# Optimization experiments

Hardware: AMD Instinct MI355X
Metric: run time of the kernel (lower is better)

The kernel has to match this reference:

```python
"""Hybrid bidirectional encoder trunk: DEPTH interleaved layers, adaLN-conditioned.

Layer i uses token mixer (i mod 4):
  0: multi-scale centred pooling mixer (PoolFormer style, windows 2/4/8/16 per channel group)
  1: differential attention (Diff-Transformer) with partial rotary (first quarter, theta=5e5)
  2: grouped-query attention with per-head q/k RMSNorm and 2-D axial rotary over a GRID_W-wide token grid
  3: short gated convolution mixer (LFM2 style), centred depthwise width-3 conv
Each layer: x += 1/2 * gate * SwiGLU(mod(norm(x)));  x += gate * Mixer(mod(norm(x)));  x += 1/2 * gate * SwiGLU(mod(norm(x)))
with mod(h) = h * (1 + scale) + shift, and shift/scale/gate from the per-sequence condition c.
Final RMSNorm.

Inputs:  x (BATCH, SEQ, D_MODEL) float32, c (BATCH, D_MODEL) float32, plus weights.
Output:  (BATCH, SEQ, D_MODEL).
"""
import math
import jax, jax.numpy as jnp
from jax import lax

D_MODEL = 1024
BATCH = 2
SEQ = 16384
DEPTH = 4

N_MIXERS = 4
D_FF = 2816
N_MOD = 9
EPS = 1e-6
Q_BLOCK = 128
GRID_W = 64

POOL_WINDOWS = (2, 4, 8, 16)
N_POOL = len(POOL_WINDOWS)
POOL_GROUP = D_MODEL // N_POOL

DIFF_HEADS = 8
DIFF_HEAD_DIM = D_MODEL // DIFF_HEADS // 2
DIFF_V_DIM = 2 * DIFF_HEAD_DIM
ROPE_THETA = 500000.0
ROT_DIM = DIFF_HEAD_DIM // 4

GQA_HEADS = 8
GQA_KV_HEADS = 2
GQA_HEAD_DIM = D_MODEL // GQA_HEADS
GQA_GROUP = GQA_HEADS // GQA_KV_HEADS
GQA_Q_DIM = GQA_HEADS * GQA_HEAD_DIM
GQA_KV_DIM = GQA_KV_HEADS * GQA_HEAD_DIM
AXIAL_THETA = 10000.0
AXIAL_DIM = GQA_HEAD_DIM // 2

CONV_WIDTH = 3


def rms_norm(x, g):
    xf = x.astype(jnp.float32)
    y = xf * lax.rsqrt(jnp.mean(xf * xf, axis=-1, keepdims=True) + EPS)
    return (y * g.astype(jnp.float32)).astype(x.dtype)


def modulate(h, shift, scale):
    return h * (1 + scale) + shift


def swiglu(h, w_gu, w_down):
    g, u = jnp.split(h @ w_gu, 2, axis=-1)
    return (jax.nn.silu(g) * u) @ w_down


def rope_tables(pos, dim, theta):
    inv = 1.0 / (theta ** (jnp.arange(0, dim, 2, dtype=jnp.float32) / dim))
    ang = pos.astype(jnp.float32)[:, None] * inv[None, :]
    return jnp.cos(ang), jnp.sin(ang)


def rope(x, cos, sin):
    half = x.shape[-1] // 2
    xf = x.astype(jnp.float32)
    x1, x2 = xf[..., :half], xf[..., half:]
    c = cos[None, :, None, :]
    s = sin[None, :, None, :]
    return jnp.concatenate([x1 * c - x2 * s, x2 * c + x1 * s], axis=-1).astype(x.dtype)


def sweep_query_blocks(fn, q):
    b, s = q.shape[:2]
    nblk = s // Q_BLOCK
    qb = jnp.moveaxis(q.reshape((b, nblk, Q_BLOCK) + q.shape[2:]), 1, 0)
    out = jnp.moveaxis(lax.map(fn, qb), 0, 1)
    return out.reshape((b, s) + out.shape[3:])


def pool_mixer(h, pool_w, pool_scale):
    b, s, d = h.shape
    cs = jnp.concatenate([jnp.zeros((b, 1, d), jnp.float32),
                          jnp.cumsum(h.astype(jnp.float32), axis=1)], axis=1)
    t = jnp.arange(s)
    diffs = []
    for g, win in enumerate(POOL_WINDOWS):
        lo = jnp.clip(t - win // 2, 0, s)
        hi = jnp.clip(t + win // 2, 0, s)
        csg = cs[..., g * POOL_GROUP:(g + 1) * POOL_GROUP]
        mean = (jnp.take(csg, hi, axis=1) - jnp.take(csg, lo, axis=1)) / (hi - lo).astype(jnp.float32)[None, :, None]
        diffs.append(mean.astype(h.dtype) - h[..., g * POOL_GROUP:(g + 1) * POOL_GROUP])
    dgrp = jnp.stack(diffs, axis=2)
    y = jnp.einsum('bsgc,gce->bsge', dgrp, pool_w).reshape(b, s, d)
    return y * pool_scale


def diff_attention(h, w_qkv, lam, subln_g, w_o, cos, sin, layer_idx):
    b, s, d = h.shape
    q, k, v = jnp.split(h @ w_qkv, 3, axis=-1)
    q = q.reshape(b, s, 2 * DIFF_HEADS, DIFF_HEAD_DIM)
    k = k.reshape(b, s, 2 * DIFF_HEADS, DIFF_HEAD_DIM)
    v = v.reshape(b, s, DIFF_HEADS, DIFF_V_DIM)
    q = jnp.concatenate([rope(q[..., :ROT_DIM], cos, sin), q[..., ROT_DIM:]], axis=-1)
    k = jnp.concatenate([rope(k[..., :ROT_DIM], cos, sin), k[..., ROT_DIM:]], axis=-1)
    q = (q * DIFF_HEAD_DIM ** -0.5).reshape(b, s, DIFF_HEADS, 2, DIFF_HEAD_DIM)
    k = k.reshape(b, s, DIFF_HEADS, 2, DIFF_HEAD_DIM)
    lam_init = 0.8 - 0.6 * math.exp(-0.3 * layer_idx)
    lf = lam.astype(jnp.float32)
    lam_full = jnp.exp(jnp.sum(lf[0] * lf[1])) - jnp.exp(jnp.sum(lf[2] * lf[3])) + lam_init

    def block(qb):
        sc = jnp.einsum('bqhcd,bkhcd->bhcqk', qb, k, preferred_element_type=jnp.float32)
        p = jax.nn.softmax(sc, axis=-1)
        a = p[:, :, 0] - lam_full * p[:, :, 1]
        return jnp.einsum('bhqk,bkhe->bqhe', a.astype(v.dtype), v)

    o = sweep_query_blocks(block, q)
    o = rms_norm(o, subln_g) * (1 - lam_init)
    return o.reshape(b, s, d) @ w_o


def gqa_axial_attention(h, w_qkv, q_norm_g, k_norm_g, w_o, cos_r, sin_r, cos_c, sin_c):
    b, s, d = h.shape
    qkv = h @ w_qkv
    q = qkv[..., :GQA_Q_DIM].reshape(b, s, GQA_HEADS, GQA_HEAD_DIM)
    k = qkv[..., GQA_Q_DIM:GQA_Q_DIM + GQA_KV_DIM].reshape(b, s, GQA_KV_HEADS, GQA_HEAD_DIM)
    v = qkv[..., GQA_Q_DIM + GQA_KV_DIM:].reshape(b, s, GQA_KV_HEADS, GQA_HEAD_DIM)
    q = rms_norm(q, q_norm_g)
    k = rms_norm(k, k_norm_g)

    def axial(t):
        return jnp.concatenate([rope(t[..., :AXIAL_DIM], cos_r, sin_r),
                                rope(t[..., AXIAL_DIM:], cos_c, sin_c)], axis=-1)

    q = (axial(q) * GQA_HEAD_DIM ** -0.5).reshape(b, s, GQA_KV_HEADS, GQA_GROUP, GQA_HEAD_DIM)
    k = axial(k)

    def block(qb):
        sc = jnp.einsum('bqgrd,bkgd->bgrqk', qb, k, preferred_element_type=jnp.float32)
        p = jax.nn.softmax(sc, axis=-1)
        return jnp.einsum('bgrqk,bkgd->bqgrd', p.astype(v.dtype), v)

    o = sweep_query_blocks(block, q)
    return o.reshape(b, s, d) @ w_o


def short_conv_mixer(h, w_in, w_conv, w_out):
    d = h.shape[-1]
    gb, gc, u = jnp.split(h @ w_in, 3, axis=-1)
    z = gc * u
    zc = lax.conv_general_dilated(z, w_conv[:, None, :], window_strides=(1,),
                                  padding=[((CONV_WIDTH - 1) // 2, (CONV_WIDTH - 1) // 2)],
                                  dimension_numbers=('NWC', 'WIO', 'NWC'),
                                  feature_group_count=d)
    return (gb * zc) @ w_out


def setup_inputs(seed: int = 0) -> dict:
    key = jax.random.key(seed)
    ks = jax.random.split(key, 24)

    def nrm(k, shape, scale):
        return jax.random.normal(k, shape, jnp.float32) * scale

    D = D_MODEL
    return {
        "x": nrm(ks[0], (BATCH, SEQ, D), 1.0),
        "c": nrm(ks[1], (BATCH, D), 1.0),
        "mod_w": nrm(ks[2], (DEPTH, D, N_MOD * D), 0.5 * D ** -0.5),
        "mod_b": nrm(ks[3], (DEPTH, N_MOD * D), 0.02),
        "norm_g": 1.0 + nrm(ks[4], (DEPTH, 3, D), 0.1),
        "ffn_w_gu": nrm(ks[5], (DEPTH, 2, D, 2 * D_FF), D ** -0.5),
        "ffn_w_down": nrm(ks[6], (DEPTH, 2, D_FF, D), D_FF ** -0.5),
        "pool_w": nrm(ks[7], (N_POOL, POOL_GROUP, POOL_GROUP), POOL_GROUP ** -0.5),
        "pool_scale": 1.0 + nrm(ks[8], (D,), 0.1),
        "diff_w_qkv": nrm(ks[9], (D, 3 * D), D ** -0.5),
        "diff_lambda": nrm(ks[10], (4, DIFF_HEAD_DIM), 0.1),
        "diff_subln_g": 1.0 + nrm(ks[11], (DIFF_V_DIM,), 0.1),
        "diff_w_o": nrm(ks[12], (D, D), D ** -0.5),
        "gqa_w_qkv": nrm(ks[13], (D, GQA_Q_DIM + 2 * GQA_KV_DIM), D ** -0.5),
        "gqa_q_norm_g": 1.0 + nrm(ks[14], (GQA_HEAD_DIM,), 0.1),
        "gqa_k_norm_g": 1.0 + nrm(ks[15], (GQA_HEAD_DIM,), 0.1),
        "gqa_w_o": nrm(ks[16], (D, D), D ** -0.5),
        "conv_w_in": nrm(ks[17], (D, 3 * D), D ** -0.5),
        "conv_w": nrm(ks[18], (CONV_WIDTH, D), CONV_WIDTH ** -0.5),
        "conv_w_out": nrm(ks[19], (D, D), D ** -0.5),
        "final_g": 1.0 + nrm(ks[20], (D,), 0.1),
    }


def reference(x, c, mod_w, mod_b, norm_g, ffn_w_gu, ffn_w_down, pool_w, pool_scale,
              diff_w_qkv, diff_lambda, diff_subln_g, diff_w_o,
              gqa_w_qkv, gqa_q_norm_g, gqa_k_norm_g, gqa_w_o,
              conv_w_in, conv_w, conv_w_out, final_g):
    s = x.shape[1]
    t = jnp.arange(s)
    cos1, sin1 = rope_tables(t, ROT_DIM, ROPE_THETA)
    rows = s // GRID_W
    row_pos = jnp.broadcast_to(jnp.arange(rows)[:, None], (rows, GRID_W)).reshape(-1)
    col_pos = jnp.broadcast_to(jnp.arange(GRID_W)[None, :], (rows, GRID_W)).reshape(-1)
    cos_r, sin_r = rope_tables(row_pos, AXIAL_DIM, AXIAL_THETA)
    cos_c, sin_c = rope_tables(col_pos, AXIAL_DIM, AXIAL_THETA)

    c_act = jax.nn.silu(c)
    for i in range(DEPTH):
        mod = (c_act @ mod_w[i] + mod_b[i])[:, None, :]
        sh0, sc0, g0, sh1, sc1, g1, sh2, sc2, g2 = jnp.split(mod, N_MOD, axis=-1)

        h = modulate(rms_norm(x, norm_g[i, 0]), sh0, sc0)
        x = x + 0.5 * g0 * swiglu(h, ffn_w_gu[i, 0], ffn_w_down[i, 0])

        h = modulate(rms_norm(x, norm_g[i, 1]), sh1, sc1)
        kind = i % N_MIXERS
        if kind == 0:
            y = pool_mixer(h, pool_w, pool_scale)
        elif kind == 1:
            y = diff_attention(h, diff_w_qkv, diff_lambda, diff_subln_g, diff_w_o, cos1, sin1, i)
        elif kind == 2:
            y = gqa_axial_attention(h, gqa_w_qkv, gqa_q_norm_g, gqa_k_norm_g, gqa_w_o,
                                    cos_r, sin_r, cos_c, sin_c)
        else:
            y = short_conv_mixer(h, conv_w_in, conv_w, conv_w_out)
        x = x + g1 * y

        h = modulate(rms_norm(x, norm_g[i, 2]), sh2, sc2)
        x = x + 0.5 * g2 * swiglu(h, ffn_w_gu[i, 1], ffn_w_down[i, 1])

    return rms_norm(x, final_g)
```

## Files before the change

### kernel.hip

```cpp
#include <hip/hip_runtime.h>
#include <hip/hip_bf16.h>
#include <hip/hip_cooperative_groups.h>
#include <cstdio>
#include <cstdint>
namespace cg = cooperative_groups;

#ifndef MK_ONE_LAUNCH
#define MK_ONE_LAUNCH 1
#endif

constexpr int D = 1024, BATCH = 2, SEQ = 16384, M = BATCH * SEQ, DEPTH = 4, DFF = 2816, NMOD = 9;
constexpr float EPS = 1e-6f;
constexpr float LAM_INIT = 0.35550906759096934f;
constexpr int NWAVES = 8, NTHR = 512;

__constant__ float INV1[8] = {1.000000000e+00f, 1.939227581e-01f, 3.760603070e-02f, 7.292665076e-03f, 1.414213446e-03f, 2.742481884e-04f, 5.318296462e-05f, 1.031338525e-05f};
__constant__ float INV2[32] = {1.000000000e+00f, 7.498942018e-01f, 5.623413324e-01f, 4.216965139e-01f, 3.162277639e-01f, 2.371373922e-01f, 1.778279394e-01f, 1.333521456e-01f, 1.000000015e-01f, 7.498941571e-02f, 5.623412877e-02f, 4.216964915e-02f, 3.162277862e-02f, 2.371373586e-02f, 1.778279431e-02f, 1.333521493e-02f, 9.999999776e-03f, 7.498942316e-03f, 5.623413250e-03f, 4.216964822e-03f, 3.162277862e-03f, 2.371373819e-03f, 1.778279431e-03f, 1.333521446e-03f, 1.000000047e-03f, 7.498941850e-04f, 5.623413017e-04f, 4.216965463e-04f, 3.162277862e-04f, 2.371373848e-04f, 1.778279402e-04f, 1.333521504e-04f};

constexpr size_t MiB = 1u << 20;
constexpr size_t WS_MODV  = 0;
constexpr size_t WS_ROPE1 = 1 * MiB;
constexpr size_t WS_AXR   = 2 * MiB;
constexpr size_t WS_AXC   = 2 * MiB + 65536;
constexpr size_t WS_BAR   = 3 * MiB;
// ... 407 lines not shown
  float m_reg = -1e30f, l_reg = 0; f32x16 o[4] = {}; bf16x8 qr[DQK / 16];
  const bf16_t* Qw = Qb + (long)(wid * QBLK + r32) * LDQ + hi * 8;
#pragma unroll
  for (int d0 = 0; d0 < DQK / 16; ++d0) qr[d0] = *reinterpret_cast<const bf16x8*>(Qw + d0 * 16);
  const int sr = tid >> 4, sc = (tid & 15) * 8, vst0 = v_st(sr, sc), vst1 = v_st(32 + sr, sc);
  const int kr64 = tid >> 3, kc64 = (tid & 7) * 8;
  const int vb0 = (int)(uintptr_t)V_lds + v_rd_base(lane);
  struct { bf16x8 vs0, vs1, ks0, ks1; } sr_[2];
#define SLOAD(i, k0) do { sr_[i].vs0 = *reinterpret_cast<const bf16x8*>(&Vh[(long)((k0) + sr) * LDV + sc]); sr_[i].vs1 = *reinterpret_cast<const bf16x8*>(&Vh[(long)((k0) + 32 + sr) * LDV + sc]); \
    if constexpr (DQK == 128) { sr_[i].ks0 = *reinterpret_cast<const bf16x8*>(&Kh[(long)((k0) + sr) * LDK + sc]); sr_[i].ks1 = *reinterpret_cast<const bf16x8*>(&Kh[(long)((k0) + 32 + sr) * LDK + sc]); } \
    else { sr_[i].ks0 = *reinterpret_cast<const bf16x8*>(&Kh[(long)((k0) + kr64) * LDK + kc64]); } } while (0)
#define SWRITE(b, i) do { *(bf16x8*)(V_lds + (b) * SHM_V + vst0) = sr_[i].vs0; *(bf16x8*)(V_lds + (b) * SHM_V + vst1) = sr_[i].vs1; \
    if constexpr (DQK == 128) { *(bf16x8*)(K_lds + (b) * SHM_K + kswz<128>(sr, sc * 2)) = sr_[i].ks0; *(bf16x8*)(K_lds + (b) * SHM_K + kswz<128>(32 + sr, sc * 2)) = sr_[i].ks1; } \
    else { *(bf16x8*)(K_lds + (b) * SHM_K + kswz<64>(kr64, kc64 * 2)) = sr_[i].ks0; } } while (0)
#define SWAIT() do { if constexpr (DQK == 128) asm volatile("s_waitcnt vmcnt(4)" ::: "memory"); else asm volatile("s_waitcnt vmcnt(3)" ::: "memory"); } while (0)
#define RESC(a) do { if (__any((a) < 1.f)) { if (hi == 0) al_l[r32] = (a); asm volatile("s_waitcnt lgkmcnt(0)" ::: "memory"); \
    _Pragma("unroll") for (int d = 0; d < 4; ++d) _Pragma("unroll") for (int r = 0; r < 16; ++r) o[d][r] *= al_l[crow(r, hi)]; } } while (0)
  f32x16 pA0, pA1, pB0, pB1; float mnA, mnB, alA, alB; bf16x8 pa0, pa1, pa2, pa3; const int NT = seq / KVBLK;
  constexpr int SE = 0, SO = 1;
  SLOAD(SE, 0); asm volatile("s_waitcnt vmcnt(0)" ::: "memory"); SWRITE(0, SE); __syncthreads();
  qkt<DQK>(pA0, pA1, K_lds, qr, r32, hi); partialSM<DQK>(pA0, pA1, m_reg, mnA, alA);
  SLOAD(SO, KVBLK); if (2 < NT) SLOAD(SE, 2 * KVBLK);
  SWAIT(); SWRITE(1, SO); __syncthreads();
  for (int j = 1; j + 1 < NT; j += 2) {
    SBAR(); qkt<DQK>(pB0, pB1, K_lds + SHM_K, qr, r32, hi);
    finishSM(pA0, pA1, alA, l_reg, pa0, pa1, pa2, pa3); SBAR();
    SLOAD(SO, (j + 2) * KVBLK); SBAR();
    pv_d0(o, vb0, pa0, pa1, pa2, pa3); partialSM<DQK>(pB0, pB1, m_reg, mnB, alB);
    __syncthreads(); SWAIT(); SWRITE(0, SE);
    RESC(alB); __syncthreads();
    SBAR(); qkt<DQK>(pA0, pA1, K_lds, qr, r32, hi);
    finishSM(pB0, pB1, alB, l_reg, pa0, pa1, pa2, pa3); SBAR();
    if (j + 3 < NT) SLOAD(SE, (j + 3) * KVBLK); SBAR();
    pv_d0(o, vb0 + (int)SHM_V, pa0, pa1, pa2, pa3); partialSM<DQK>(pA0, pA1, m_reg, mnA, alA);
    __syncthreads(); SWAIT(); SWRITE(1, SO);
    RESC(alA); __syncthreads();
  }
  SBAR(); qkt<DQK>(pB0, pB1, K_lds + SHM_K, qr, r32, hi);
  finishSM(pA0, pA1, alA, l_reg, pa0, pa1, pa2, pa3); SBAR();
  pv_d0(o, vb0, pa0, pa1, pa2, pa3); partialSM<DQK>(pB0, pB1, m_reg, mnB, alB);
  __syncthreads(); RESC(alB);
  finishSM(pB0, pB1, alB, l_reg, pa0, pa1, pa2, pa3); SBAR();
  pv_d0(o, vb0 + (int)SHM_V, pa0, pa1, pa2, pa3);
  if (hi == 0) li_l[r32] = l_reg; asm volatile("s_waitcnt lgkmcnt(0)" ::: "memory");
  float rli[16];
#pragma unroll
  for (int r = 0; r < 16; ++r) rli[r] = __builtin_amdgcn_rcpf(li_l[crow(r, hi)]);
  if constexpr (MODE == 0) {
    bf16_t* Ow = ea.O + (long)(wid * QBLK) * LDO;
#pragma unroll
    for (int r = 0; r < 16; ++r) { const int orow = crow(r, hi);
#pragma unroll
      for (int d0 = 0; d0 < 4; ++d0) Ow[(long)orow * LDO + d0 * 32 + r32] = (bf16_t)(cvtpk(o[d0][r] * rli[r], 0.f) & 0xffffu); }
  } else if constexpr (MODE == 1) {
    float* Sw = ea.S0 + (wid * QBLK) * 128;
#pragma unroll
    for (int r = 0; r < 16; ++r) { const int orow = crow(r, hi);
#pragma unroll
      for (int d0 = 0; d0 < 4; ++d0) Sw[orow * 128 + d0 * 32 + r32] = o[d0][r] * rli[r]; }
  } else {
    const volatile float* Sw = ea.S0 + (wid * QBLK) * 128;
    bf16_t* Ow = ea.O + (long)(wid * QBLK) * LDO;
    float gv[4];
#pragma unroll
    for (int d0 = 0; d0 < 4; ++d0) gv[d0] = ea.g[d0 * 32 + r32] * (1.0f - LAM_INIT);
#pragma unroll
    for (int r = 0; r < 16; ++r) { const int orow = crow(r, hi); float dv[4]; float ss = 0.f;
#pragma unroll
      for (int d0 = 0; d0 < 4; ++d0) { dv[d0] = Sw[orow * 128 + d0 * 32 + r32] - ea.lam * (o[d0][r] * rli[r]); ss += dv[d0] * dv[d0]; }
#pragma unroll
      for (int x = 1; x < 32; x <<= 1) ss += __shfl_xor(ss, x);
      const float rstd = 1.0f / sqrtf(ss * (1.0f / 128.0f) + EPS);
#pragma unroll
      for (int d0 = 0; d0 < 4; ++d0) Ow[(long)orow * LDO + d0 * 32 + r32] = (bf16_t)(cvtpk(dv[d0] * rstd * gv[d0], 0.f) & 0xffffu); }
  }
  __syncthreads();
#undef SLOAD
#undef SWRITE
#undef SWAIT
#undef RESC
}

typedef short v4i16_t __attribute__((ext_vector_type(4)));
#define PP_NEGM(dqk) (true)
#ifndef PP_GRP
#define PP_GRP(w) ((w) >> 2)
#endif
constexpr int PP_NS = 4;
constexpr int PP_VOFF = PP_NS * 16384, PP_WSOFF = 2 * PP_NS * 16384, PP_LDS = PP_WSOFF + NW * 256;
#ifndef PP_THRL
#define PP_THRL 11.5f
#endif
constexpr float THRL = PP_THRL;
__device__ __forceinline__ int swap23(int k) { return (k & ~0xC) | ((k & 4) << 1) | ((k & 8) >> 1); }
#define PP_WAITBAR() asm volatile("s_waitcnt vmcnt(0) lgkmcnt(0)\n\ts_barrier" ::: "memory")
#define PP_WAITBAR_N(N) asm volatile("s_waitcnt vmcnt(%0) lgkmcnt(0)\n\ts_barrier" :: "n"(N) : "memory")
#define PP_BAR() asm volatile("s_waitcnt lgkmcnt(0)\n\ts_barrier" ::: "memory")
template <int DQK, int WHAT  > struct PPA {
  static constexpr int NQ = WHAT == 2 ? 0 : DQK / 8, NF = NQ + (WHAT >= 1 ? 16 : 0), PD = DQK == 128 ? 4 : 8, HOFF = 32 * DQK * 2;
  static constexpr int ops(int i) { return i < NQ ? 1 : 2; }
  static constexpr int newer(int i) { int n = 0; for (int k = i + 1; k < NF && k <= i + PD; ++k) n += ops(k); return n > 15 ? 15 : n; }
  template <int I> static __device__ __forceinline__ void load(bf16x8 (&F)[NF], const int (&ka)[DQK / 16], int va) {
    if constexpr (I < NQ) { constexpr int d0 = I >> 1, h = I & 1;
      asm volatile("ds_read_b128 %0, %1 offset:%2" : "=&v"(F[I]) : "v"(ka[d0]), "n"(h * HOFF)); }
    else { constexpr int x = I - NQ, ks = x >> 2, d = x & 3; s16x4 lo, hi;
      asm volatile("ds_read_b64_tr_b16 %0, %1 offset:%2" : "=&v"(lo) : "v"(va), "n"(v_rd_off(d, ks, 0)));
      asm volatile("ds_read_b64_tr_b16 %0, %1 offset:%2" : "=&v"(hi) : "v"(va), "n"(v_rd_off(d, ks, 1)));
      F[I] = (bf16x8){lo[0], lo[1], lo[2], lo[3], hi[0], hi[1], hi[2], hi[3]}; }
  }
  template <int I> static __device__ __forceinline__ void pre(bf16x8 (&F)[NF], const int (&ka)[DQK / 16], int va) {
    if constexpr (I < PD && I < NF) { load<I>(F, ka, va); pre<I + 1>(F, ka, va); }
  }
  template <int I> static __device__ __forceinline__ void step(f32x16& S0, f32x16& S1, f32x16 (&o)[4], const bf16x8 (&qr)[DQK / 16], const bf16x8 (&pa)[4], bf16x8 (&F)[NF], const int (&ka)[DQK / 16], int va, const f32x16& negm) {
    if constexpr (I < NF) {
      if constexpr (I + PD < NF) load<I + PD>(F, ka, va);
      asm volatile("s_waitcnt lgkmcnt(%1)" : "+v"(F[I]) : "n"(newer(I)));
      if constexpr (I < NQ) { constexpr int d0 = I >> 1;
        if constexpr ((I & 1) == 0) { if constexpr (d0 == 0) S0 = __builtin_amdgcn_mfma_f32_32x32x16_bf16(F[I], qr[d0], PP_NEGM(DQK) ? negm : f32x16{}, 0, 0, 0); else S0 = __builtin_amdgcn_mfma_f32_32x32x16_bf16(F[I], qr[d0], S0, 0, 0, 0); }
        else                        { if constexpr (d0 == 0) S1 = __builtin_amdgcn_mfma_f32_32x32x16_bf16(F[I], qr[d0], PP_NEGM(DQK) ? negm : f32x16{}, 0, 0, 0); else S1 = __builtin_amdgcn_mfma_f32_32x32x16_bf16(F[I], qr[d0], S1, 0, 0, 0); }
      } else { constexpr int x = I - NQ, ks = x >> 2, d = x & 3; o[d] = __builtin_amdgcn_mfma_f32_32x32x16_bf16(pa[ks], F[I], o[d], 0, 0, 0); }
      __builtin_amdgcn_sched_barrier(0);
      step<I + 1>(S0, S1, o, qr, pa, F, ka, va, negm);
    }
  }
};
template <int DQK, int WHAT, int NFV>
__device__ __forceinline__ void pp_seg_pre(bf16x8 (&F)[NFV], const int (&ka)[DQK / 16], int va) {
  static_assert(NFV == PPA<DQK, WHAT>::NF, "fragment array size");
  __builtin_amdgcn_sched_barrier(0);
  PPA<DQK, WHAT>::template pre<0>(F, ka, va);
  __builtin_amdgcn_sched_barrier(0);
}
template <int DQK, int WHAT, int NFV>
__device__ __forceinline__ void pp_seg_run(f32x16& S0, f32x16& S1, f32x16 (&o)[4], const bf16x8 (&qr)[DQK / 16], const bf16x8 (&pa)[4], bf16x8 (&F)[NFV], const int (&ka)[DQK / 16], int va, f32x16& lsum, const f32x16& negm) {
  static_assert(NFV == PPA<DQK, WHAT>::NF, "fragment array size");
  using P = PPA<DQK, WHAT>;
  __builtin_amdgcn_sched_barrier(0);
  P::template step<0>(S0, S1, o, qr, pa, F, ka, va, negm);
  if constexpr (WHAT >= 1) {
    bf16x8 ones; { const u32x4 w = {0x3f803f80u, 0x3f803f80u, 0x3f803f80u, 0x3f803f80u}; ones = __builtin_bit_cast(bf16x8, w); }
#pragma unroll
    for (int ks = 0; ks < 4; ++ks) lsum = __builtin_amdgcn_mfma_f32_32x32x16_bf16(pa[ks], ones, lsum, 0, 0, 0);
  }
}
template <int DQK, int LDQ, int LDK, int LDV, int LDO, int MODE>
__device__ __forceinline__ void attn_pp_body(const bf16_t* __restrict__ Qb, const bf16_t* __restrict__ Kh, const bf16_t* __restrict__ Vh, const EpiArgs ea, int seq, LAS char* lds, int tstart) {
  constexpr int SHM_K = KVBLK * DQK * 2, SHM_VV = KVBLK * DV * 2, NKP = DQK == 128 ? 2 : 1;
  int tid_ = threadIdx.x; asm volatile("" : "+v"(tid_));
  const int tid = tid_, wid = __builtin_amdgcn_readfirstlane(tid >> 6), lane = tid & 63, r32 = lane & 31, hi = lane >> 5, grp = PP_GRP(wid);
  LAS float* al_l = (LAS float*)(lds + PP_WSOFF) + wid * 64; LAS float* li_l = al_l + 32;
  int koff[NKP], voff[2];
#pragma unroll
  for (int i = 0; i < NKP; ++i) { const int o = (wid + 8 * i) * 1024 + lane * 16;
    if constexpr (DQK == 128) { const int row = o >> 8, cb = (o & 255) ^ ((row & 15) << 4); koff[i] = row * LDK + (cb >> 1); }
    else { const int row = o >> 7, cb = (o & 127) ^ (((row >> 1) & 7) << 4); koff[i] = row * LDK + (cb >> 1); } }
#pragma unroll
  for (int i = 0; i < 2; ++i) { const int o = (wid + 8 * i) * 1024 + lane * 16, sub = o >> 9, within = (o & 511) >> 1;
    const int kk = (sub >> 2) * 8 + (within >> 5), c = (sub & 3) * 32 + (within & 31), s_ = swap23(kk), p_ = s_ & 15;
    const int key = (s_ & ~15) + (p_ & 3) + ((p_ >> 2) & 1) * 8 + ((p_ >> 3) & 1) * 4; voff[i] = key * LDV + c; }
#define DMA_K(t, slot) do { _Pragma("unroll") for (int i_ = 0; i_ < NKP; ++i_) __builtin_amdgcn_global_load_lds((const unsigned*)(Kh + (size_t)(t) * KVBLK * LDK + koff[i_]), \
    (LAS unsigned*)(lds + (slot) * SHM_K + (wid + 8 * i_) * 1024), 16, 0, 0); } while (0)
#define DMA_V(t, slot) do { _Pragma("unroll") for (int i_ = 0; i_ < 2; ++i_) __builtin_amdgcn_global_load_lds((const unsigned*)(Vh + (size_t)(t) * KVBLK * LDV + voff[i_]), \
    (LAS unsigned*)(lds + PP_VOFF + (slot) * SHM_VV + (wid + 8 * i_) * 1024), 16, 0, 0); } while (0)
  const int NT = seq / KVBLK, TM = NT - 1;
  DMA_K(tstart & TM, 0); DMA_V(tstart & TM, 0); DMA_K((tstart + 1) & TM, 1); DMA_V((tstart + 1) & TM, 1); DMA_K((tstart + 2) & TM, 2);
  bf16x8 qr[DQK / 16];
  { const bf16_t* Qw = Qb + (long)(wid * QBLK + r32) * LDQ + hi * 8;
#pragma unroll
    for (int d0 = 0; d0 < DQK / 16; ++d0) qr[d0] = *reinterpret_cast<const bf16x8*>(Qw + d0 * 16); }
  float m_ref = 0.f; f32x16 o[4] = {}; f32x16 lsum = {}; f32x16 negm = {}; f32x16 S0, S1; bf16x8 pa[4] = {};
  const int ldsb = (int)(unsigned)(size_t)lds;
  const int vrb = ldsb + PP_VOFF + v_rd_base(lane);
  int kz[DQK / 16];
#pragma unroll
  for (int d0 = 0; d0 < DQK / 16; ++d0) kz[d0] = ldsb + kswz<DQK>(r32, d0 * 32 + hi * 16);
  PP_WAITBAR();
  if (grp == 1) PP_BAR();
#define PP_FADD(a, b) ((a) + (b))
#define PK8(P, BASE, OUT) do { const u32x4 w_ = {cvtpk(P[BASE + 0], P[BASE + 1]), cvtpk(P[BASE + 2], P[BASE + 3]), cvtpk(P[BASE + 4], P[BASE + 5]), cvtpk(P[BASE + 6], P[BASE + 7])}; OUT = __builtin_bit_cast(bf16x8, w_); } while (0)
#if defined(PROBE_B)
#define PROBE_B_CODE { float d_ = m_ref; _Pragma("unroll") for (int q_ = 0; q_ < 64; ++q_) d_ = __builtin_fmaf(d_, 1.0001f, 0.5f); asm volatile("" :: "v"(d_)); }
#else
// ... 206 lines not shown
        for (int u = F.tid; u < 2048; u += NTHR) cact[u] = silu_f(c[u]);
        __syncthreads();
        float* MODV = (float*)(ws + WS_MODV);
        for (int item = F.bid; item < 144; item += F.G) {
            const int i = item / 36, cb = item % 36;
            const float* W = a->in[2] + (size_t)i * 1024 * 9216 + cb * 256 + 4 * F.lane;
            f32x4 a0 = {0.f, 0.f, 0.f, 0.f}, a1 = a0;
            const int kbeg = F.wave * 128;
#pragma unroll 8
            for (int k = kbeg; k < kbeg + 128; ++k) { const f32x4 w = *(const f32x4*)(W + (size_t)k * 9216); a0 += w * cact[k]; a1 += w * cact[1024 + k]; }
            *(LAS f32x4*)(red + (F.wave * 2 + 0) * 256 + 4 * F.lane) = a0;
            *(LAS f32x4*)(red + (F.wave * 2 + 1) * 256 + 4 * F.lane) = a1;
            __syncthreads();
            { const int b = F.tid >> 8, col = F.tid & 255; float s = a->in[3][i * 9216 + cb * 256 + col];
#pragma unroll
              for (int w = 0; w < 8; ++w) s += red[(w * 2 + b) * 256 + col];
              MODV[(size_t)(i * 2 + b) * 9216 + cb * 256 + col] = s; }
            __syncthreads();
        }
        __syncthreads();
    }
    if (F.bid == 0) { unsigned* bw = (unsigned*)(ws + WS_BAR); int t0 = threadIdx.x; asm volatile("" : "+v"(t0)); for (int u = t0; u < XCD_BAR_WORDS; u += NTHR) bw[u] = 0u; }
    {
        float* R1 = (float*)(ws + WS_ROPE1); float* AX = (float*)(ws + WS_AXR);
        const int gt = F.gw * 64 + F.lane, NT = F.NGW * 64;
        for (int idx = gt; idx < SEQ * 8; idx += NT) { const int t = idx >> 3, j = idx & 7; float c, s; sincos_acc((float)t * INV1[j], c, s); R1[t * 16 + j] = c; R1[t * 16 + 8 + j] = s; }
        for (int idx = gt; idx < 256 * 32; idx += NT) { const int p = idx >> 5, f = idx & 31; float c, s; sincos_acc((float)p * INV2[f], c, s); AX[p * 64 + f] = c; AX[p * 64 + 32 + f] = s; }
    }
    {
        LAS float* scr = (LAS float*)(F.lds + F.wave * 16384);
        int base = 0;
        for (int mat = 0; mat < 26; ++mat) {
            const float* src; bf16_t* dst; int K, N, mode = 0;
            if (mat < 8)       { src = a->in[5] + (size_t)mat * D * 2 * DFF; dst = (bf16_t*)(ws + WS_WGU + (size_t)mat * SZ_WGU1); K = D; N = 2 * DFF; mode = 1; }
            else if (mat < 16) { src = a->in[6] + (size_t)(mat - 8) * DFF * D; dst = (bf16_t*)(ws + WS_WDN + (size_t)(mat - 8) * SZ_WDN1); K = DFF; N = D; }
            else if (mat < 20) { src = a->in[7] + (size_t)(mat - 16) * 65536; dst = (bf16_t*)(ws + WS_WPOOL) + (size_t)(mat - 16) * 65536; K = 256; N = 256; }
            else if (mat == 20) { src = a->in[9];  dst = (bf16_t*)(ws + WS_WDQKV); K = D; N = 3072; }
            else if (mat == 21) { src = a->in[12]; dst = (bf16_t*)(ws + WS_WDO);   K = D; N = D; }
            else if (mat == 22) { src = a->in[13]; dst = (bf16_t*)(ws + WS_WGQKV); K = D; N = 1536; }
            else if (mat == 23) { src = a->in[16]; dst = (bf16_t*)(ws + WS_WGO);   K = D; N = D; }
            else if (mat == 24) { src = a->in[17]; dst = (bf16_t*)(ws + WS_WCIN);  K = D; N = 3072; mode = 2; }
            else                { src = a->in[19]; dst = (bf16_t*)(ws + WS_WCOUT); K = D; N = D; }
            const int nblk = N / 32, nitems = (K / 64) * nblk;
            int first = (F.gw - base) % F.NGW; if (first < 0) first += F.NGW;
            for (int it = first; it < nitems; it += F.NGW) { const int kb = it / nblk, nb = it % nblk; transpose_item(src, K, N, dst, kb * 64, nb * 32, dest_row(mode, nb * 32), scr, F.lane); }
            base = (base + nitems) % F.NGW;
        }
    }
}

template <bool FINAL, bool XF32>
__device__ __forceinline__ void norm_phase(const Ctx& F, const void* xv, bf16_t* xn, float* xo, const float* g, const float* sh, const float* sc) {
    for (int b = 0; b < BATCH; ++b) {
        f32x4 A[4], Bv[4];
#pragma unroll
        for (int j = 0; j < 4; ++j) { const int col = 4 * F.lane + 256 * j; A[j] = *(const f32x4*)(g + col);
            if (!FINAL) { A[j] = A[j] * (*(const f32x4*)(sc + (size_t)b * 9216 + col) + 1.0f); Bv[j] = *(const f32x4*)(sh + (size_t)b * 9216 + col); } }
        for (int m0 = b * SEQ + F.gw; m0 < (b + 1) * SEQ; m0 += 2 * F.NGW) {
            f32x4 v[2][4]; float s[2] = {0.f, 0.f};
#pragma unroll
            for (int q = 0; q < 2; ++q) { const size_t m = (size_t)(m0 + q * F.NGW);
                if (XF32) { const f32x4* xr = (const f32x4*)((const float*)xv + m * D) + F.lane;
#pragma unroll
                    for (int j = 0; j < 4; ++j) v[q][j] = xr[64 * j];
                } else { const v2u* xr = (const v2u*)((const bf16_t*)xv + m * D) + F.lane;
#pragma unroll
                    for (int j = 0; j < 4; ++j) v[q][j] = half4_to_f32(xr[64 * j]); } }
#pragma unroll
            for (int q = 0; q < 2; ++q)
#pragma unroll
                for (int j = 0; j < 4; ++j) s[q] += (v[q][j].x * v[q][j].x + v[q][j].y * v[q][j].y) + (v[q][j].z * v[q][j].z + v[q][j].w * v[q][j].w);
#pragma unroll
            for (int q = 0; q < 2; ++q) { const size_t m = (size_t)(m0 + q * F.NGW);
                const float rstd = 1.0f / sqrtf(wave_sum(s[q]) * (1.0f / D) + EPS);
                if (FINAL) { f32x4* o = (f32x4*)(xo + m * D) + F.lane;
#pragma unroll
                    for (int j = 0; j < 4; ++j) o[64 * j] = v[q][j] * rstd * A[j];
                } else { v2u* o = (v2u*)(xn + m * D) + F.lane;
#pragma unroll
                    for (int j = 0; j < 4; ++j) { const f32x4 h = v[q][j] * rstd * A[j] + Bv[j]; v2u w; w.x = cvt_pk_bf16(h.x, h.y); w.y = cvt_pk_bf16(h.z, h.w); o[64 * j] = w; } } }
        }
    }
}
__device__ __forceinline__ void pooldiff_phase(const Ctx& F, const bf16_t* xn, bf16_t* pd) {
    const int gt = F.gw * 64 + F.lane, NT = F.NGW * 64;
    for (int task = gt; task < M * 128; task += NT) {
        const int m = task >> 7, c8 = task & 127, t = m & (SEQ - 1), b0 = m - t, hw = 1 << (c8 >> 5);
        const int lo = t - hw < 0 ? 0 : t - hw, hi = t + hw > SEQ ? SEQ : t + hw;
        float acc[8] = {0.f, 0.f, 0.f, 0.f, 0.f, 0.f, 0.f, 0.f}; v4u self = {0u, 0u, 0u, 0u};
        for (int r = lo; r < hi; ++r) { const v4u w = *(const v4u*)(xn + (size_t)(b0 + r) * D + c8 * 8); if (r == t) self = w;
            acc[0] += bf_lo(w.x); acc[1] += bf_hi(w.x); acc[2] += bf_lo(w.y); acc[3] += bf_hi(w.y); acc[4] += bf_lo(w.z); acc[5] += bf_hi(w.z); acc[6] += bf_lo(w.w); acc[7] += bf_hi(w.w); }
        const float inv = 1.0f / (float)(hi - lo);
        v4u o; o.x = cvt_pk_bf16(acc[0] * inv - bf_lo(self.x), acc[1] * inv - bf_hi(self.x)); o.y = cvt_pk_bf16(acc[2] * inv - bf_lo(self.y), acc[3] * inv - bf_hi(self.y));
        o.z = cvt_pk_bf16(acc[4] * inv - bf_lo(self.z), acc[5] * inv - bf_hi(self.z)); o.w = cvt_pk_bf16(acc[6] * inv - bf_lo(self.w), acc[7] * inv - bf_hi(self.w));
        *(v4u*)(pd + (size_t)m * D + c8 * 8) = o;
    }
}
__device__ __forceinline__ void conv_phase(const Ctx& F, const bf16_t* z, const bf16_t* gbuf, const float* wc, bf16_t* ca) {
    const int gt = F.gw * 64 + F.lane, NT = F.NGW * 64;
    for (int task = gt; task < M * 128; task += NT) {
        const int m = task >> 7, c8 = task & 127, t = m & (SEQ - 1);
        const v4u zero = {0u, 0u, 0u, 0u};
        const v4u zm = t > 0 ? *(const v4u*)(z + (size_t)(m - 1) * D + c8 * 8) : zero;
        const v4u z0 = *(const v4u*)(z + (size_t)m * D + c8 * 8);
        const v4u zp = t < SEQ - 1 ? *(const v4u*)(z + (size_t)(m + 1) * D + c8 * 8) : zero;
        const v4u gv = *(const v4u*)(gbuf + (size_t)m * D + c8 * 8);
        float w0[8], w1[8], w2[8];
#pragma unroll
        for (int e = 0; e < 8; ++e) { w0[e] = wc[c8 * 8 + e]; w1[e] = wc[D + c8 * 8 + e]; w2[e] = wc[2 * D + c8 * 8 + e]; }
        float r[8];
#define CV(e, f, comp) r[e] = f(gv.comp) * (w0[e] * f(zm.comp) + w1[e] * f(z0.comp) + w2[e] * f(zp.comp))
        CV(0, bf_lo, x); CV(1, bf_hi, x); CV(2, bf_lo, y); CV(3, bf_hi, y); CV(4, bf_lo, z); CV(5, bf_hi, z); CV(6, bf_lo, w); CV(7, bf_hi, w);
#undef CV
        v4u o; o.x = cvt_pk_bf16(r[0], r[1]); o.y = cvt_pk_bf16(r[2], r[3]); o.z = cvt_pk_bf16(r[4], r[5]); o.w = cvt_pk_bf16(r[6], r[7]);
        *(v4u*)(ca + (size_t)m * D + c8 * 8) = o;
    }
}
__device__ __forceinline__ void qknorm_phase(const Ctx& F, bf16_t* Q, bf16_t* K, const float* qg, const float* kg, const float* ax) {
    const int gt = F.gw * 64 + F.lane, NT = F.NGW * 64, sub = F.lane & 15;
    float gq[8], gk[8];
#pragma unroll
    for (int e = 0; e < 8; ++e) { gq[e] = qg[sub * 8 + e]; gk[e] = kg[sub * 8 + e]; }
    for (int task = gt >> 4; task < M * 10; task += NT >> 4) {
        const int m = task / 10, hh = task % 10, t = m & (SEQ - 1);
        bf16_t* p = hh < 8 ? Q + (size_t)m * 1024 + hh * 128 + sub * 8 : K + (size_t)m * 256 + (hh - 8) * 128 + sub * 8;
        const v4u w = *(const v4u*)p;
        float v[8] = {bf_lo(w.x), bf_hi(w.x), bf_lo(w.y), bf_hi(w.y), bf_lo(w.z), bf_hi(w.z), bf_lo(w.w), bf_hi(w.w)};
        float ss = 0.f;
#pragma unroll
        for (int e = 0; e < 8; ++e) ss += v[e] * v[e];
        ss += __shfl_xor(ss, 1); ss += __shfl_xor(ss, 2); ss += __shfl_xor(ss, 4); ss += __shfl_xor(ss, 8);
        const float rstd = 1.0f / sqrtf(ss * (1.0f / 128.0f) + EPS);
#pragma unroll
        for (int e = 0; e < 8; ++e) v[e] = v[e] * rstd * (hh < 8 ? gq[e] : gk[e]);
        const int pos = sub < 8 ? (t >> 6) : (t & 63);
        const float* cs = ax + pos * 64 + (sub & 3) * 8;
        const bool second = (sub & 4) != 0;
        const float qs = hh < 8 ? 0.12751743074602467f : 1.0f;
        float o[8];
#pragma unroll
        for (int e = 0; e < 8; ++e) { const float pv = __shfl_xor(v[e], 4); const float c = cs[e], s = cs[32 + e]; o[e] = (second ? (v[e] * c + pv * s) : (v[e] * c - pv * s)) * qs; }
        v4u ow; ow.x = cvt_pk_bf16(o[0], o[1]); ow.y = cvt_pk_bf16(o[2], o[3]); ow.z = cvt_pk_bf16(o[4], o[5]); ow.w = cvt_pk_bf16(o[6], o[7]);
        *(v4u*)p = ow;
    }
}

__global__ void __launch_bounds__(NTHR, 2) fwd_kernel(Args a) {
    extern __shared__ __attribute__((aligned(16))) unsigned char lds_raw[];
    const int ph_lo = a.ph_lo, ph_hi = a.ph_hi;
#define XB_ST() ((volatile LAS unsigned*)((LAS unsigned char*)lds_raw + LDS_BYTES - 64))
    if (threadIdx.x == 0) { XB_ST()[0] = 0u; XB_ST()[1] = 0u; }
    __syncthreads();
#define PHASE_SETUP() \
        KArgs ap = (KArgs)__builtin_amdgcn_kernarg_segment_ptr();     \
        asm volatile("" : "+s"(ap)); \
        unsigned char* ws = ap->ws; \
        float* MODV = (float*)(ws + WS_MODV); \
        bf16_t* XN = (bf16_t*)(ws + WS_XN); bf16_t* ACT = (bf16_t*)(ws + WS_ACT); \
        bf16_t* QB = (bf16_t*)(ws + WS_Q); bf16_t* KB = (bf16_t*)(ws + WS_K); bf16_t* VB = (bf16_t*)(ws + WS_V); bf16_t* AO = (bf16_t*)(ws + WS_AO); \
        float* X = ap->out; bf16_t* XB = (bf16_t*)(ws + WS_XB); \
        Ctx F;                                                      \
        F.lds = (LAS unsigned char*)lds_raw; F.ldsg = (char*)lds_raw; \
        { int t_ = threadIdx.x; asm volatile("" : "+v"(t_)); F.tid = t_; } \
        F.lane = F.tid & 63; F.wave = __builtin_amdgcn_readfirstlane(F.tid >> 6); \
        F.G = gridDim.x; F.bid = blockIdx.x; F.gw = F.bid * NWAVES + F.wave; F.NGW = F.G * NWAVES; \
        (void)MODV; (void)XN; (void)ACT; (void)QB; (void)KB; (void)VB; (void)AO; (void)X; (void)XB;
#define SEAM(PH, MORE) do { if (MORE) { \
            const bool one_launch_ = (ap->ph_lo == 0 && ap->ph_hi == NPH); \
            if (one_launch_ && (PH) > 0) { XcdBarrier xb; xb.bar = (unsigned*)(ap->ws + WS_BAR); xb.x = xb_xcc_id(); xb.st = XB_ST(); xcd_barrier(xb); } \
            else { cg::this_grid().sync(); \
                if (one_launch_) { unsigned* bw = (unsigned*)(ap->ws + WS_BAR); if (threadIdx.x == 0) (void)xb_add(&bw[XB_XCNT(xb_xcc_id())], 1u); } } } } while (0)
    int ph = ph_lo;
    if (ph == 0 && ph < ph_hi) { PHASE_SETUP(); if constexpr (ENM & 1) prologue(F, ap); SEAM(0, 1 < ph_hi); ph = 1; }
    int rep = 0; (void)rep;
    for (; ph < ph_hi; ++ph) {
        if (!phase_active(ph)) continue;
        PHASE_SETUP();
        if (false) {}
        else if (ph == NPH - 1) { if constexpr (ENM & 2) norm_phase<true, false>(F, XB, nullptr, X, ap->in[20], nullptr, nullptr); }
        else {
            const int i = (ph - 1) / 11, s = (ph - 1) % 11, kind = i & 3;
            const float* mv = MODV + (size_t)i * 2 * 9216;
            if (s == 0 || s == 3 || s == 8) { if constexpr (ENM & 2) {
                const int j = s == 0 ? 0 : (s == 3 ? 1 : 2);
                if (i == 0 && s == 0) norm_phase<false, true>(F, ap->in[0], XN, nullptr, ap->in[4] + (size_t)(i * 3 + j) * D, mv + (3 * j) * D, mv + (3 * j + 1) * D);
                else norm_phase<false, false>(F, XB, XN, nullptr, ap->in[4] + (size_t)(i * 3 + j) * D, mv + (3 * j) * D, mv + (3 * j + 1) * D); }
            } else if (s == 1 || s == 9) { if constexpr (ENM & 4) {
                const int f = s == 1 ? 0 : 1;
                pg8::Gemm g{XN, (const bf16_t*)(ws + WS_WGU + (size_t)(i * 2 + f) * SZ_WGU1), M, 2 * DFF, D, D, D, 0};
                pg8::StaticOrder S; S.init(M, 2 * DFF, F.G, F.bid);
                pg8::EpiSwiglu E{ACT, DFF};
                pg8::gemm_phase<pg8::EpiSwiglu, pg8::StaticOrder, true, true>(F.lds, g, S, E); }
            } else if (s == 2 || s == 10) { if constexpr (ENM & 8) {
                const int f = s == 2 ? 0 : 1;
                pg8::Gemm g{ACT, (const bf16_t*)(ws + WS_WDN + (size_t)(i * 2 + f) * SZ_WDN1), M, D, DFF, DFF, DFF, 0};
                pg8::StaticOrder S; S.init(M, D, F.G, F.bid);
                pg8::EpiRes E{(i == 0 && s == 2) ? (const void*)ap->in[0] : (const void*)XB, (i == 0 && s == 2) ? 1 : 0, XB, mv + (f == 0 ? 2 : 8) * D, nullptr, 0.5f};
                pg8::gemm_phase<pg8::EpiRes, pg8::StaticOrder, true, true>(F.lds, g, S, E); }
// ... 100 lines not shown
```

Before: 11.21 ms.

## Use sliding-window sums for pooling and register reuse in conv phase

The pooling mixer phase now processes runs of 32 consecutive tokens per thread and keeps a running window sum, adding and subtracting edge rows instead of re-reading up to 32 rows per output. The short conv phase likewise walks 32 tokens per thread, rotating neighbour rows through registers and loading the conv weights once per run. The diff also disables the negative-max path for the 128-dim attention variant and raises its LDS prefetch depth from 4 to 6. The run-based loops cut redundant global loads but reduce the number of parallel tasks, and each thread's consecutive accesses are strided by a full row.

```diff
diff --git a/kernel.hip b/kernel.hip
--- a/kernel.hip
+++ b/kernel.hip
@@ -513,7 +513,7 @@
 }
 
 typedef short v4i16_t __attribute__((ext_vector_type(4)));
-#define PP_NEGM(dqk) (true)
+#define PP_NEGM(dqk) ((dqk) == 64)
 #ifndef PP_GRP
 #define PP_GRP(w) ((w) >> 2)
 #endif
@@ -528,7 +528,7 @@
 #define PP_WAITBAR_N(N) asm volatile("s_waitcnt vmcnt(%0) lgkmcnt(0)\n\ts_barrier" :: "n"(N) : "memory")
 #define PP_BAR() asm volatile("s_waitcnt lgkmcnt(0)\n\ts_barrier" ::: "memory")
 template <int DQK, int WHAT  > struct PPA {
-  static constexpr int NQ = WHAT == 2 ? 0 : DQK / 8, NF = NQ + (WHAT >= 1 ? 16 : 0), PD = DQK == 128 ? 4 : 8, HOFF = 32 * DQK * 2;
+  static constexpr int NQ = WHAT == 2 ? 0 : DQK / 8, NF = NQ + (WHAT >= 1 ? 16 : 0), PD = DQK == 128 ? 6 : 8, HOFF = 32 * DQK * 2;
   static constexpr int ops(int i) { return i < NQ ? 1 : 2; }
   static constexpr int newer(int i) { int n = 0; for (int k = i + 1; k < NF && k <= i + PD; ++k) n += ops(k); return n > 15 ? 15 : n; }
   template <int I> static __device__ __forceinline__ void load(bf16x8 (&F)[NF], const int (&ka)[DQK / 16], int va) {
@@ -901,38 +901,53 @@
         }
     }
 }
+__device__ __forceinline__ void unpack_bf8(const v4u w, float (&f)[8]) { f[0] = bf_lo(w.x); f[1] = bf_hi(w.x); f[2] = bf_lo(w.y); f[3] = bf_hi(w.y); f[4] = bf_lo(w.z); f[5] = bf_hi(w.z); f[6] = bf_lo(w.w); f[7] = bf_hi(w.w); }
 __device__ __forceinline__ void pooldiff_phase(const Ctx& F, const bf16_t* xn, bf16_t* pd) {
     const int gt = F.gw * 64 + F.lane, NT = F.NGW * 64;
-    for (int task = gt; task < M * 128; task += NT) {
-        const int m = task >> 7, c8 = task & 127, t = m & (SEQ - 1), b0 = m - t, hw = 1 << (c8 >> 5);
-        const int lo = t - hw < 0 ? 0 : t - hw, hi = t + hw > SEQ ? SEQ : t + hw;
-        float acc[8] = {0.f, 0.f, 0.f, 0.f, 0.f, 0.f, 0.f, 0.f}; v4u self = {0u, 0u, 0u, 0u};
-        for (int r = lo; r < hi; ++r) { const v4u w = *(const v4u*)(xn + (size_t)(b0 + r) * D + c8 * 8); if (r == t) self = w;
-            acc[0] += bf_lo(w.x); acc[1] += bf_hi(w.x); acc[2] += bf_lo(w.y); acc[3] += bf_hi(w.y); acc[4] += bf_lo(w.z); acc[5] += bf_hi(w.z); acc[6] += bf_lo(w.w); acc[7] += bf_hi(w.w); }
-        const float inv = 1.0f / (float)(hi - lo);
-        v4u o; o.x = cvt_pk_bf16(acc[0] * inv - bf_lo(self.x), acc[1] * inv - bf_hi(self.x)); o.y = cvt_pk_bf16(acc[2] * inv - bf_lo(self.y), acc[3] * inv - bf_hi(self.y));
-        o.z = cvt_pk_bf16(acc[4] * inv - bf_lo(self.z), acc[5] * inv - bf_hi(self.z)); o.w = cvt_pk_bf16(acc[6] * inv - bf_lo(self.w), acc[7] * inv - bf_hi(self.w));
-        *(v4u*)(pd + (size_t)m * D + c8 * 8) = o;
+    for (int task = gt; task < (M / 32) * 128; task += NT) {
+        const int c8 = task & 127, m0 = (task >> 7) * 32, t0 = m0 & (SEQ - 1), b0 = m0 - t0, hw = 1 << (c8 >> 5);
+        const bf16_t* col = xn + (size_t)b0 * D + c8 * 8;
+        float acc[8] = {0.f, 0.f, 0.f, 0.f, 0.f, 0.f, 0.f, 0.f};
+        for (int d = -8; d < 8; ++d) { const int r = t0 + d; if (d >= -hw && d < hw && r >= 0 && r < SEQ) { float f[8]; unpack_bf8(*(const v4u*)(col + (size_t)r * D), f);
+#pragma unroll
+                for (int e = 0; e < 8; ++e) acc[e] += f[e]; } }
+        for (int i = 0; i < 32; ++i) { const int t = t0 + i;
+            const int lo = t - hw < 0 ? 0 : t - hw, hi = t + hw > SEQ ? SEQ : t + hw; const float inv = 1.0f / (float)(hi - lo);
+            float sf[8]; unpack_bf8(*(const v4u*)(col + (size_t)t * D), sf);
+            v4u o; o.x = cvt_pk_bf16(acc[0] * inv - sf[0], acc[1] * inv - sf[1]); o.y = cvt_pk_bf16(acc[2] * inv - sf[2], acc[3] * inv - sf[3]);
+            o.z = cvt_pk_bf16(acc[4] * inv - sf[4], acc[5] * inv - sf[5]); o.w = cvt_pk_bf16(acc[6] * inv - sf[6], acc[7] * inv - sf[7]);
+            *(v4u*)(pd + (size_t)(b0 + t) * D + c8 * 8) = o;
+            if (t - hw >= 0) { float f[8]; unpack_bf8(*(const v4u*)(col + (size_t)(t - hw) * D), f);
+#pragma unroll
+                for (int e = 0; e < 8; ++e) acc[e] -= f[e]; }
+            if (t + hw < SEQ) { float f[8]; unpack_bf8(*(const v4u*)(col + (size_t)(t + hw) * D), f);
+#pragma unroll
+                for (int e = 0; e < 8; ++e) acc[e] += f[e]; }
+        }
     }
 }
 __device__ __forceinline__ void conv_phase(const Ctx& F, const bf16_t* z, const bf16_t* gbuf, const float* wc, bf16_t* ca) {
     const int gt = F.gw * 64 + F.lane, NT = F.NGW * 64;
-    for (int task = gt; task < M * 128; task += NT) {
-        const int m = task >> 7, c8 = task & 127, t = m & (SEQ - 1);
+    for (int task = gt; task < (M / 32) * 128; task += NT) {
+        const int c8 = task & 127, m0 = (task >> 7) * 32, t0 = m0 & (SEQ - 1);
+        float w0[8], w1[8], w2[8];
+#pragma unroll
+        for (int e = 0; e < 8; ++e) { w0[e] = wc[c8 * 8 + e]; w1[e] = wc[D + c8 * 8 + e]; w2[e] = wc[2 * D + c8 * 8 + e]; }
         const v4u zero = {0u, 0u, 0u, 0u};
-        const v4u zm = t > 0 ? *(const v4u*)(z + (size_t)(m - 1) * D + c8 * 8) : zero;
-        const v4u z0 = *(const v4u*)(z + (size_t)m * D + c8 * 8);
-        const v4u zp = t < SEQ - 1 ? *(const v4u*)(z + (size_t)(m + 1) * D + c8 * 8) : zero;
-        const v4u gv = *(const v4u*)(gbuf + (size_t)m * D + c8 * 8);
-        float w0[8], w1[8], w2[8];
-#pragma unroll
-        for (int e = 0; e < 8; ++e) { w0[e] = wc[c8 * 8 + e]; w1[e] = wc[D + c8 * 8 + e]; w2[e] = wc[2 * D + c8 * 8 + e]; }
-        float r[8];
-#define CV(e, f, comp) r[e] = f(gv.comp) * (w0[e] * f(zm.comp) + w1[e] * f(z0.comp) + w2[e] * f(zp.comp))
-        CV(0, bf_lo, x); CV(1, bf_hi, x); CV(2, bf_lo, y); CV(3, bf_hi, y); CV(4, bf_lo, z); CV(5, bf_hi, z); CV(6, bf_lo, w); CV(7, bf_hi, w);
-#undef CV
-        v4u o; o.x = cvt_pk_bf16(r[0], r[1]); o.y = cvt_pk_bf16(r[2], r[3]); o.z = cvt_pk_bf16(r[4], r[5]); o.w = cvt_pk_bf16(r[6], r[7]);
-        *(v4u*)(ca + (size_t)m * D + c8 * 8) = o;
+        float zm[8], z0[8], zp[8], gv[8];
+        unpack_bf8(t0 > 0 ? *(const v4u*)(z + (size_t)(m0 - 1) * D + c8 * 8) : zero, zm);
+        unpack_bf8(*(const v4u*)(z + (size_t)m0 * D + c8 * 8), z0);
+        for (int i = 0; i < 32; ++i) { const int m = m0 + i, t = t0 + i;
+            unpack_bf8(t < SEQ - 1 ? *(const v4u*)(z + (size_t)(m + 1) * D + c8 * 8) : zero, zp);
+            unpack_bf8(*(const v4u*)(gbuf + (size_t)m * D + c8 * 8), gv);
+            float r[8];
+#pragma unroll
+            for (int e = 0; e < 8; ++e) r[e] = gv[e] * (w0[e] * zm[e] + w1[e] * z0[e] + w2[e] * zp[e]);
+            v4u o; o.x = cvt_pk_bf16(r[0], r[1]); o.y = cvt_pk_bf16(r[2], r[3]); o.z = cvt_pk_bf16(r[4], r[5]); o.w = cvt_pk_bf16(r[6], r[7]);
+            *(v4u*)(ca + (size_t)m * D + c8 * 8) = o;
+#pragma unroll
+            for (int e = 0; e < 8; ++e) { zm[e] = z0[e]; z0[e] = zp[e]; }
+        }
     }
 }
 __device__ __forceinline__ void qknorm_phase(const Ctx& F, bf16_t* Q, bf16_t* K, const float* qg, const float* kg, const float* ax) {
```

Measured after the change: 11.13 ms. No clear change (-0.7%).
